# Kernel tuning notes

Hardware: AMD Instinct MI355X
Metric: run time of the kernel (lower is better)

## Reference

```python
import math
import jax
import jax.numpy as jnp
from jax import lax
import numpy as np

D_MODEL = 1024
BATCH = 8
SEQ = 8192
DEPTH = 2

GRID_W = 64
HEAD_DIM = 64
N_BRANCH = 4
BRANCH_W = 512
A_HEADS = 4
A_QK_W = A_HEADS * 2 * HEAD_DIM
A_V_W = A_HEADS * 2 * HEAD_DIM
B_PATTERNS = ((128, 1), (512, 4), (2048, 16))
B_HEADS = 8
B_QBLOCK = 64
B_W = B_HEADS * HEAD_DIM
C_HEADS = 8
C_W = C_HEADS * HEAD_DIM
NA_KH = 8
NA_KW = 16
NA_COLBLOCK = 16
NA_COLSPAN = 32
D_HEADS = 8
D_KV_HEADS = 2
D_Q_W = D_HEADS * HEAD_DIM
D_KV_W = D_KV_HEADS * HEAD_DIM
ROPE_THETA = 10000.0
Q_BLOCK = 128
D_FF = 4 * D_MODEL
GATE_W = N_BRANCH * D_MODEL
IN_W = 2 * A_QK_W + A_V_W + 3 * B_W * 3 + 3 * C_W + D_Q_W + 2 * D_KV_W + GATE_W
EPS = 1e-6
NEG_INF = -1e30
F32 = jnp.float32


def rms_norm(x, g):
    xf = x.astype(F32)
    y = xf * lax.rsqrt(jnp.mean(xf * xf, axis=-1, keepdims=True) + EPS)
    return (y * g.astype(F32)).astype(x.dtype)


def alibi_slopes(n):
    return jnp.asarray(np.array([2.0 ** (-8.0 * (i + 1) / n) for i in range(n)], dtype=np.float32))


def split_cols(x, sizes):
    points, acc = [], 0
    for s in sizes[:-1]:
        acc += s
        points.append(acc)
    return jnp.split(x, points, axis=-1)


def diff_attention(q, k, v, lam, subln_g, out_scale):
    B_, S, H = q.shape[:3]
    nb = S // Q_BLOCK
    slopes = alibi_slopes(H)
    pos = jnp.arange(S)
    scale = HEAD_DIM ** -0.5
    qb = q.reshape(B_, nb, Q_BLOCK, H, 2, HEAD_DIM).transpose(1, 0, 2, 3, 4, 5)

    def block(args):
        i, qi = args
        tq = i * Q_BLOCK + jnp.arange(Q_BLOCK)
        dist = jnp.abs(tq[:, None] - pos[None, :]).astype(F32)
        bias = -slopes[:, None, None] * dist[None]
        s = jnp.einsum('bqhcd,bshcd->bhcqs', qi, k, preferred_element_type=F32) * scale
        p = jax.nn.softmax(s + bias[None, :, None], axis=-1)
        a = p[:, :, 0] - lam * p[:, :, 1]
        return jnp.einsum('bhqs,bshe->bqhe', a.astype(v.dtype), v)

    o = lax.map(block, (jnp.arange(nb), qb))
    o = o.transpose(1, 0, 2, 3, 4).reshape(B_, S, H, 2 * HEAD_DIM)
    o = rms_norm(o, subln_g) * out_scale
    return o.reshape(B_, S, H * 2 * HEAD_DIM)


def dilated_pattern(q, k, v, dil, radius, slopes):
    B_, S, H, Dh = q.shape
    L = S // dil
    nb = -(-L // B_QBLOCK)
    Lp = nb * B_QBLOCK
    pad = Lp - L

    def to_sub(x):
        return x.reshape(B_, L, dil, H, Dh).transpose(0, 2, 1, 3, 4)

    qs = jnp.pad(to_sub(q), ((0, 0), (0, 0), (0, pad), (0, 0), (0, 0)))
    ks = jnp.pad(to_sub(k), ((0, 0), (0, 0), (radius, pad + radius), (0, 0), (0, 0)))
    vs = jnp.pad(to_sub(v), ((0, 0), (0, 0), (radius, pad + radius), (0, 0), (0, 0)))
    span = B_QBLOCK + 2 * radius
    kidx = jnp.arange(nb)[:, None] * B_QBLOCK + jnp.arange(span)[None, :]
    kb = ks[:, :, kidx]
    vb = vs[:, :, kidx]
    qb = qs.reshape(B_, dil, nb, B_QBLOCK, H, Dh)
    qpos = jnp.arange(Lp).reshape(nb, B_QBLOCK)
    kpos = kidx - radius
    rel = kpos[:, None, :] - qpos[:, :, None]
    valid = (jnp.abs(rel) <= radius) & (kpos[:, None, :] >= 0) & (kpos[:, None, :] < L)
    dist = (jnp.abs(rel) * dil).astype(F32)
    bias = -slopes[None, :, None, None] * dist[:, None]
    s = jnp.einsum('bjnqhd,bjnkhd->bjnhqk', qb, kb, preferred_element_type=F32) * (Dh ** -0.5) + bias
    s = jnp.where(valid[:, None], s, NEG_INF)
    m = jnp.max(s, axis=-1)
    p = jnp.exp(s - m[..., None])
    den = jnp.sum(p, axis=-1)
    o = jnp.einsum('bjnhqk,bjnkhd->bjnqhd', p.astype(v.dtype), vb, preferred_element_type=F32)
    o = o / den.transpose(0, 1, 2, 4, 3)[..., None]
    o = o.reshape(B_, dil, Lp, H, Dh)[:, :, :L].transpose(0, 2, 1, 3, 4).reshape(B_, S, H, Dh)

    def back(t):
        t = t.transpose(0, 1, 2, 4, 3).reshape(B_, dil, Lp, H)[:, :, :L]
        return t.transpose(0, 2, 1, 3).reshape(B_, S, H)

    return o, back(m), back(den)


def dilated_mixture(b_qkv):
    B_, S = b_qkv.shape[:2]
    slopes = alibi_slopes(B_HEADS)
    outs, ms, dens = [], [], []
    for g, (window, dil) in enumerate(B_PATTERNS):
        o, m, den = dilated_pattern(b_qkv[:, :, g, 0], b_qkv[:, :, g, 1], b_qkv[:, :, g, 2],
                                    dil, window // (2 * dil), slopes)
        outs.append(o)
        ms.append(m)
        dens.append(den)
    m_star = jnp.max(jnp.stack(ms), axis=0)
    ws = [d * jnp.exp(m - m_star) for d, m in zip(dens, ms)]
    num = ws[0][..., None] * outs[0]
    tot = ws[0]
    for w, o in zip(ws[1:], outs[1:]):
        num = num + w[..., None] * o
        tot = tot + w
    out = num / tot[..., None]
    return out.astype(b_qkv.dtype).reshape(B_, S, B_W)


def neighbourhood_attention(q, k, v, rpb):
    B_, S, H, Dh = q.shape
    rows = S // GRID_W
    kh = min(NA_KH, rows)
    ncb = GRID_W // NA_COLBLOCK
    K = kh * NA_COLSPAN
    qg = q.reshape(B_, rows, GRID_W, H, Dh)
    kg = k.reshape(B_, rows, GRID_W, H, Dh)
    vg = v.reshape(B_, rows, GRID_W, H, Dh)
    qcol = jnp.arange(GRID_W).reshape(ncb, NA_COLBLOCK)
    qstart = jnp.clip(qcol - NA_KW // 2, 0, GRID_W - NA_KW)
    kstart = jnp.clip(jnp.arange(ncb) * NA_COLBLOCK - NA_KW // 2, 0, GRID_W - NA_COLSPAN)
    kcol = kstart[:, None] + jnp.arange(NA_COLSPAN)[None, :]
    col_ok = (kcol[:, None, :] >= qstart[:, :, None]) & (kcol[:, None, :] < qstart[:, :, None] + NA_KW)
    mask = jnp.broadcast_to(col_ok[:, :, None, :], (ncb, NA_COLBLOCK, kh, NA_COLSPAN)).reshape(ncb, NA_COLBLOCK, K)
    col_idx = jnp.clip(kcol[:, None, :] - qcol[:, :, None] + NA_KW - 1, 0, 2 * NA_KW - 2)

    def row_fn(r):
        rs = jnp.clip(r - kh // 2, 0, rows - kh)
        kr = lax.dynamic_slice_in_dim(kg, rs, kh, axis=1)[:, :, kcol]
        vr = lax.dynamic_slice_in_dim(vg, rs, kh, axis=1)[:, :, kcol]
        kr = kr.transpose(0, 2, 1, 3, 4, 5).reshape(B_, ncb, K, H, Dh)
        vr = vr.transpose(0, 2, 1, 3, 4, 5).reshape(B_, ncb, K, H, Dh)
        qr = lax.dynamic_index_in_dim(qg, r, axis=1, keepdims=False).reshape(B_, ncb, NA_COLBLOCK, H, Dh)
        row_idx = rs + jnp.arange(kh) - r + NA_KH - 1
        bias = rpb[:, row_idx[None, None, :, None], col_idx[:, :, None, :]]
        bias = bias.reshape(H, ncb, NA_COLBLOCK, K).astype(F32)
        s = jnp.einsum('bcqhd,bckhd->bhcqk', qr, kr, preferred_element_type=F32) * (Dh ** -0.5) + bias[None]
        s = jnp.where(mask[None, None], s, NEG_INF)
        p = jax.nn.softmax(s, axis=-1)
        o = jnp.einsum('bhcqk,bckhd->bcqhd', p.astype(vr.dtype), vr)
        return o.reshape(B_, GRID_W, H, Dh)

    o = lax.map(row_fn, jnp.arange(rows))
    return o.transpose(1, 0, 2, 3, 4).reshape(B_, S, H * Dh)


def _rotate(x, pos):
    n = x.shape[-1] // 2
    inv = ROPE_THETA ** (-jnp.arange(n, dtype=F32) / n)
    ang = pos.astype(F32)[:, None] * inv[None, :]
    cos = jnp.cos(ang)[None, :, None, :]
    sin = jnp.sin(ang)[None, :, None, :]
    x1, x2 = x[..., :n], x[..., n:]
    return jnp.concatenate([x1 * cos - x2 * sin, x2 * cos + x1 * sin], axis=-1)


def axial_rope(x, row_pos, col_pos):
    xf = x.astype(F32)
    half = x.shape[-1] // 2
    out = jnp.concatenate([_rotate(xf[..., :half], row_pos), _rotate(xf[..., half:], col_pos)], axis=-1)
    return out.astype(x.dtype)


def gqa_attention(q, k, v):
    B_, S, Hq, Dh = q.shape
    Hkv = k.shape[2]
    rep = Hq // Hkv
    nb = S // Q_BLOCK
    qb = q.reshape(B_, nb, Q_BLOCK, Hkv, rep, Dh).transpose(1, 0, 2, 3, 4, 5)

    def block(qi):
        s = jnp.einsum('bqgrd,bsgd->bgrqs', qi, k, preferred_element_type=F32) * (Dh ** -0.5)
        p = jax.nn.softmax(s, axis=-1)
        return jnp.einsum('bgrqs,bsgd->bqgrd', p.astype(v.dtype), v)

    o = lax.map(block, qb)
    return o.transpose(1, 0, 2, 3, 4, 5).reshape(B_, S, Hq * Dh)


def setup_inputs(seed: int = 0) -> dict:
    key = jax.random.key(seed)
    ks = jax.random.split(key, 14)

    def nrm(k, shape, scale):
        return scale * jax.random.normal(k, shape, F32)

    return {
        'x': nrm(ks[0], (BATCH, SEQ, D_MODEL), 1.0),
        'norm_mix': 1.0 + nrm(ks[1], (DEPTH, D_MODEL), 0.05),
        'w_in': nrm(ks[2], (DEPTH, D_MODEL, IN_W), D_MODEL ** -0.5),
        'b_gate': nrm(ks[3], (DEPTH, GATE_W), 0.1),
        'diff_lambda': nrm(ks[4], (DEPTH, 4, HEAD_DIM), 0.1),
        'diff_subln': 1.0 + nrm(ks[5], (DEPTH, 2 * HEAD_DIM), 0.05),
        'na_rpb': nrm(ks[6], (DEPTH, C_HEADS, 2 * NA_KH - 1, 2 * NA_KW - 1), 0.1),
        'qk_norm': 1.0 + nrm(ks[7], (DEPTH, 2, HEAD_DIM), 0.05),
        'w_branch': nrm(ks[8], (DEPTH, N_BRANCH, BRANCH_W, D_MODEL), BRANCH_W ** -0.5),
        'w_out': nrm(ks[9], (DEPTH, D_MODEL, D_MODEL), D_MODEL ** -0.5),
        'norm_ffn': 1.0 + nrm(ks[10], (DEPTH, D_MODEL), 0.05),
        'w_ff1': nrm(ks[11], (DEPTH, D_MODEL, D_FF), D_MODEL ** -0.5),
        'w_ff2': nrm(ks[12], (DEPTH, D_FF, D_MODEL), D_FF ** -0.5),
        'norm_final': 1.0 + nrm(ks[13], (D_MODEL,), 0.05),
    }


def reference(x, norm_mix, w_in, b_gate, diff_lambda, diff_subln, na_rpb, qk_norm, w_branch, w_out,
              norm_ffn, w_ff1, w_ff2, norm_final):
    B_, S, _ = x.shape
    pos = jnp.arange(S)
    row_pos = pos // GRID_W
    col_pos = pos % GRID_W
    sizes = [A_QK_W, A_QK_W, A_V_W, len(B_PATTERNS) * 3 * B_W, C_W, C_W, C_W, D_Q_W, D_KV_W, D_KV_W, GATE_W]
    for l in range(DEPTH):
        h = rms_norm(x, norm_mix[l])
        proj = jnp.einsum('bsd,de->bse', h, w_in[l])
        a_q, a_k, a_v, b_qkv, c_q, c_k, c_v, d_q, d_k, d_v, gate = split_cols(proj, sizes)

        lamp = diff_lambda[l].astype(F32)
        lam_init = 0.8 - 0.6 * math.exp(-0.3 * l)
        lam = jnp.exp(jnp.sum(lamp[0] * lamp[1])) - jnp.exp(jnp.sum(lamp[2] * lamp[3])) + lam_init
        y_a = diff_attention(a_q.reshape(B_, S, A_HEADS, 2, HEAD_DIM), a_k.reshape(B_, S, A_HEADS, 2, HEAD_DIM),
                             a_v.reshape(B_, S, A_HEADS, 2 * HEAD_DIM), lam, diff_subln[l], 1.0 - lam_init)

        y_b = dilated_mixture(b_qkv.reshape(B_, S, len(B_PATTERNS), 3, B_HEADS, HEAD_DIM))

        y_c = neighbourhood_attention(c_q.reshape(B_, S, C_HEADS, HEAD_DIM), c_k.reshape(B_, S, C_HEADS, HEAD_DIM),
                                      c_v.reshape(B_, S, C_HEADS, HEAD_DIM), na_rpb[l])

        qd = axial_rope(rms_norm(d_q.reshape(B_, S, D_HEADS, HEAD_DIM), qk_norm[l, 0]), row_pos, col_pos)
        kd = axial_rope(rms_norm(d_k.reshape(B_, S, D_KV_HEADS, HEAD_DIM), qk_norm[l, 1]), row_pos, col_pos)
        y_d = gqa_attention(qd, kd, d_v.reshape(B_, S, D_KV_HEADS, HEAD_DIM))

# ... rest of the reference not shown
```

## Files before the change

kernel.hip:

```cpp
#include <hip/hip_runtime.h>
#include <hip/hip_cooperative_groups.h>
#include <hip/hip_bf16.h>
#include <cstdio>
#include <cstdint>
#include <cmath>
namespace cg = cooperative_groups;

constexpr int BATCH = 8, SEQ = 8192, DM = 1024, NTOK = BATCH * SEQ, INW = 12544, DFF = 4096, DEPTH = 2;
constexpr int GB = 2, TG = GB * SEQ, NGRP = BATCH / GB;
constexpr float EPS = 1e-6f;
constexpr float LOG2E = 1.4426950408889634f;
constexpr float C2 = 0.125f * LOG2E;
constexpr int COL_AQ = 0, COL_AK = 512, COL_AV = 1024, COL_B = 1536, COL_CQ = 6144, COL_CK = 6656, COL_CV = 7168, COL_DQ = 7680, COL_DK = 8192, COL_DV = 8320, COL_GATE = 8448;
constexpr size_t MiB = 1u << 20;
constexpr size_t WS_WIN = 0, WS_WBR = 49 * MiB, WS_WOUT = 57 * MiB, WS_W1 = 61 * MiB, WS_W2 = 77 * MiB, WS_STAT = 93 * MiB, WS_H = 96 * MiB, WS_ATMP = 128 * MiB,
                 WS_BTMP = 160 * MiB, WS_Y = 208 * MiB, WS_MERGED = 272 * MiB, WS_Z = 304 * MiB, WS_PROJ = 432 * MiB, WS_NRM = 824 * MiB, WS_END = 825 * MiB;
constexpr int LDS_BYTES = 147456, TAB_OFF = 131072;

#define LAS __attribute__((address_space(3)))
typedef unsigned short bf16_t;
typedef short bf16x8 __attribute__((ext_vector_type(8)));
typedef float f32x4 __attribute__((ext_vector_type(4)));
typedef unsigned u32x4 __attribute__((ext_vector_type(4)));
typedef unsigned u32x2 __attribute__((ext_vector_type(2)));

__device__ __forceinline__ unsigned f2bf(float f) { unsigned u = __builtin_bit_cast(unsigned, f); return (u + 0x7fffu + ((u >> 16) & 1u)) >> 16; }
__device__ __forceinline__ unsigned pk2(float lo, float hi) { return f2bf(lo) | (f2bf(hi) << 16); }
__device__ __forceinline__ float bflo(unsigned w) { return __uint_as_float(w << 16); }
__device__ __forceinline__ float bfhi(unsigned w) { return __uint_as_float(w & 0xffff0000u); }
__device__ __forceinline__ float wave_sum(float v) {
#pragma unroll
    for (int o = 1; o < 64; o <<= 1) v += __shfl_xor(v, o);
    return v;
}

namespace pg8 {
constexpr int BM = 256, BK = 64, HALF = 128, HTB = HALF * BK * 2, STAGE_BYTES = 8 * HTB, NXCD = 8, WGM = 8;
__host__ __device__ __forceinline__ int lds_byte(int r, int c) { const int st = (r >> 4) * 2 + (c >> 5), rr = r & 15, cc = c & 31, ob = rr * 64 + cc * 2; return st * 1024 + (ob ^ (((ob >> 9) & 1) << 5)); }
__host__ __device__ __forceinline__ void stage_rc(int b, int& R, int& C) { const int st = b / 1024, sb = b % 1024, swz = sb ^ (((sb >> 9) & 1) << 5); R = (st >> 1) * 16 + swz / 64; C = (st & 1) * 32 + (swz % 64) / 2; }
__host__ __device__ __forceinline__ int perm32(int rho) { const int n = rho >> 4, i = rho & 15; return 8 * (i >> 2) + 4 * n + (i & 3); }

struct Unit { int pm, pn; };
struct Gemm { const bf16_t* A; const bf16_t* Bt; int lda, ldb, K, adiv, astride; };

struct StaticOrder {
    int nM, nN, nwg, G, c;
    __device__ void init(int M, int N, int G_, int c_) { nM = M / BM; nN = N / BM; nwg = nM * nN; G = G_; c = c_; }
    __device__ bool next(int i, Unit& u) const {
        const long L = (long)i * G + c; if (L >= nwg) return false;
        int wgid = (int)L; { const int q = nwg / NXCD, r = nwg % NXCD, xcd = wgid % NXCD, off = wgid / NXCD; wgid = (xcd < r ? xcd * (q + 1) : r * (q + 1) + (xcd - r) * q) + off; }
        const int nig = WGM * nN, gid = wgid / nig, fm = gid * WGM, gsz = (nM - fm) < WGM ? (nM - fm) : WGM;
        u.pm = fm + ((wgid % nig) % gsz); u.pn = (wgid % nig) / gsz; return true;
    }
};

__device__ __forceinline__ unsigned cvt_pk_bf16(float lo, float hi) { unsigned r; asm volatile("v_cvt_pk_bf16_f32 %0, %1, %2" : "=v"(r) : "v"(lo), "v"(hi)); return r; }

template <int MODE> struct Epi {
    bf16_t* O; float* Of; const float* base; const float* bias; int ldc;
    __device__ __forceinline__ void operator()(const f32x4 (&acc)[2][2][4][2], const Unit& u, int wr, int wc, int fr, int fq) const {
        const int row0 = u.pm * BM + wr * 64 + fr, col0 = u.pn * BM + wc * 32 + 8 * fq;
        int kind = 0; float sc = 1.f;
        if (MODE == 0) { const int pn = u.pn; if (pn >= 33) kind = 2; else if (pn < 2 || pn == 6 || pn == 7 || pn == 12 || pn == 13 || pn == 18 || pn == 19 || pn == 24 || pn == 25) sc = C2; }
#pragma unroll
        for (int ai = 0; ai < 2; ++ai)
#pragma unroll
            for (int m = 0; m < 4; ++m) { const size_t roff = (size_t)(row0 + ai * HALF + m * 16) * ldc;
#pragma unroll
                for (int bj = 0; bj < 2; ++bj) { const int col = col0 + bj * HALF; f32x4 v0 = acc[ai][bj][m][0], v1 = acc[ai][bj][m][1];
                    if (MODE == 3) {
                        const f32x4 b0 = *(const f32x4*)(base + roff + col), b1 = *(const f32x4*)(base + roff + col + 4);
                        *(f32x4*)(Of + roff + col) = b0 + v0; *(f32x4*)(Of + roff + col + 4) = b1 + v1;
                    } else {
                        if (MODE == 0) {
                            if (kind == 2) { const f32x4 g0 = *(const f32x4*)(bias + col - COL_GATE), g1 = *(const f32x4*)(bias + col - COL_GATE + 4);
#pragma unroll
                                for (int e = 0; e < 4; ++e) { v0[e] = 1.f / (1.f + __expf(-(v0[e] + g0[e]))); v1[e] = 1.f / (1.f + __expf(-(v1[e] + g1[e]))); } }
                            else { v0 = v0 * sc; v1 = v1 * sc; }
                        }
                        if (MODE == 2) {
#pragma unroll
                            for (int e = 0; e < 4; ++e) { const float a = fmaxf(v0[e], 0.f), b = fmaxf(v1[e], 0.f); v0[e] = a * a; v1[e] = b * b; } }
                        u32x4 w; w.x = cvt_pk_bf16(v0[0], v0[1]); w.y = cvt_pk_bf16(v0[2], v0[3]); w.z = cvt_pk_bf16(v1[0], v1[1]); w.w = cvt_pk_bf16(v1[2], v1[3]);
                        *(u32x4*)(O + roff + col) = w;
                    } } }
    }
};

template <class EpiT>
__device__ __forceinline__ void gemm_phase(LAS unsigned char* lds, const Gemm g, const StaticOrder& S, const EpiT& E) {
    int tid_ = threadIdx.x; asm volatile("" : "+v"(tid_));
    const int tid = tid_, wid = __builtin_amdgcn_readfirstlane(tid >> 6), lane = tid & 63, wr = wid >> 2, wc = wid & 3, fr = lane & 15, fq = lane >> 4;
    const int K = g.K, nt = K / BK;
    unsigned voffA[2], voffB[2];
#pragma unroll
    for (int i = 0; i < 2; ++i) { int R, C; stage_rc(tid * 16 + i * 8192, R, C); const int Rb = (R & ~31) + perm32(R & 31);
        voffA[i] = (unsigned)(R * g.lda + C) * 2u; voffB[i] = (unsigned)(Rb * g.ldb + C) * 2u; }
    const size_t kstep = (size_t)(BK * 2);
    const size_t hA = (size_t)HALF * g.lda * 2, hB = (size_t)HALF * g.ldb * 2;
    const size_t tA = 2 * hA, tB = 2 * hB;
// ... 299 lines not shown
  for (; t + 1 < NT; t += 2) {
    STEP(pB0, pB1, pA0, pA1, t, (t + 3 < NT), (t + 1 < NT), (t + 1 < NT));         ENDW(t);     RESC(); ROT();
    STEP(pA0, pA1, pB0, pB1, t + 1, (t + 4 < NT), (t + 2 < NT), (t + 2 < NT));     ENDW(t + 1); RESC(); ROT();
  }
  STEP(pB0, pB1, pA0, pA1, NT - 1, false, false, false); RESC();
  { float sacc = pB0[0] + pB0[1]; _Pragma("unroll") for (int r = 2; r < 16; ++r) sacc += pB0[r]; _Pragma("unroll") for (int r = 0; r < 16; ++r) sacc += pB1[r]; l_reg += sacc;
    pw0 = (u32x4){PKW(pB0, 0), PKW(pB0, 2), PKW(pB0, 4), PKW(pB0, 6)}; pw1 = (u32x4){PKW(pB0, 8), PKW(pB0, 10), PKW(pB0, 12), PKW(pB0, 14)}; pw2 = (u32x4){PKW(pB1, 0), PKW(pB1, 2), PKW(pB1, 4), PKW(pB1, 6)}; pw3 = (u32x4){PKW(pB1, 8), PKW(pB1, 10), PKW(pB1, 12), PKW(pB1, 14)};
    SBAR(); pv(o, vb0 + sl_cur, PAF(0), PAF(1), PAF(2), PAF(3)); }
  #undef PKW
  #undef PAF
  #undef VFR
  #undef PIN
  #undef MX3
  #undef GAPA
  #undef GAPB
  #undef EX
  #undef VRD
  #undef KRD
  #undef STEP
  #undef ENDW
  { auto rr = __builtin_amdgcn_permlane32_swap(__float_as_uint(l_reg), __float_as_uint(l_reg), false, false); l_reg = __uint_as_float(rr[0]) + __uint_as_float(rr[1]); }
  if (MODE == MB) { if (hi == 0) { float* sp = A_.stat + (wid * QBLK + r32) * A_.ss; sp[0] = mhat; sp[1] = l_reg; } }
  if (hi == 0) wsf[32 + r32] = l_reg; asm volatile("s_waitcnt lgkmcnt(0)" ::: "memory");
  float rli[16];
  #pragma unroll
  for (int r = 0; r < 16; ++r) rli[r] = __builtin_amdgcn_rcpf(wsf[32 + crow(r, hi)]);
  bf16* Ow = A_.O + (wid * QBLK) * A_.os;
  { bf16* stg = (bf16*)(shm + LDS_OST) + wid * 2048;
    #pragma unroll
    for (int r = 0; r < 16; ++r) { const int orow = crow(r, hi);
      #pragma unroll
      for (int d0 = 0; d0 < 2; ++d0) stg[orow * 64 + d0 * 32 + r32] = __float2bfloat16(o[d0][r] * rli[r]); }
    asm volatile("s_waitcnt lgkmcnt(0)" ::: "memory");
    #pragma unroll
    for (int i = 0; i < 4; ++i) { const int row = i * 8 + (lane >> 3), ch = lane & 7; const u32x4 v = *(const u32x4*)(stg + row * 64 + ch * 8); *(u32x4*)(Ow + row * A_.os + ch * 8) = v; } }
  asm volatile("s_waitcnt lgkmcnt(0)\n\ts_barrier" ::: "memory");
  #undef DMA_K
  #undef DMA_V
  #undef TT
  #undef CMASK
  #undef CIN
  #undef NEGM_SET
  #undef START
  #undef RESC
  #undef ROT
}
#undef SBAR
#undef WAIT_BAR
}

__device__ __forceinline__ void transpose_item(const float* W, int K, int N, bf16_t* WT, LAS float* scr, int item, int lane) {
    const int nblk = N / 32, kb = item / nblk, nb = item % nblk, k0 = 64 * kb, n0 = 32 * nb;
#pragma unroll 8
    for (int i = 0; i < 32; ++i) { const int kk = 2 * i + (lane >> 5); scr[kk * 33 + (lane & 31)] = W[(size_t)(k0 + kk) * N + n0 + (lane & 31)]; }
    asm volatile("s_waitcnt lgkmcnt(0)" ::: "memory");
    const int c = lane & 7;
#pragma unroll
    for (int j = 0; j < 4; ++j) { const int n = (lane >> 3) + 8 * j; const LAS float* s = scr + (8 * c) * 33 + n;
        u32x4 o; o.x = pk2(s[0 * 33], s[1 * 33]); o.y = pk2(s[2 * 33], s[3 * 33]); o.z = pk2(s[4 * 33], s[5 * 33]); o.w = pk2(s[6 * 33], s[7 * 33]);
        *(u32x4*)(WT + (size_t)(n0 + n) * K + k0 + 8 * c) = o; }
    asm volatile("s_waitcnt lgkmcnt(0)" ::: "memory");
}
__device__ __forceinline__ void rms_row_bf16(const float* xrow, const float* g, bf16_t* orow, int lane) {
    const f32x4* xr = (const f32x4*)xrow + lane; const f32x4* gr = (const f32x4*)g + lane;
    f32x4 v[4]; float s = 0.f;
#pragma unroll
    for (int j = 0; j < 4; ++j) { v[j] = xr[64 * j]; s += (v[j].x * v[j].x + v[j].y * v[j].y) + (v[j].z * v[j].z + v[j].w * v[j].w); }
    const float rs = rsqrtf(wave_sum(s) * (1.f / DM) + EPS);
    u32x2* o8 = (u32x2*)orow + lane;
#pragma unroll
    for (int j = 0; j < 4; ++j) { const f32x4 gg = gr[64 * j]; u32x2 w; w.x = pk2(v[j].x * rs * gg.x, v[j].y * rs * gg.y); w.y = pk2(v[j].z * rs * gg.z, v[j].w * rs * gg.w); o8[64 * j] = w; }
}
__device__ __forceinline__ void sincos_red(float a, float& s, float& c) {
    const float q = rintf(a * 0.636619772367581f); const int iq = (int)q;
    float r = fmaf(q, -1.5703125f, a); r = fmaf(q, -4.837512969970703125e-4f, r); r = fmaf(q, -7.54978995489188216e-8f, r);
    const float r2 = r * r;
    const float sp = r + r * r2 * (-1.6666654611e-1f + r2 * (8.3321608736e-3f + r2 * (-1.9515295891e-4f)));
    const float cp = 1.0f - 0.5f * r2 + r2 * r2 * (4.166664568298827e-2f + r2 * (-1.388731625493765e-3f + r2 * 2.443315711809948e-5f));
    const int k = iq & 3;
    s = (k == 0) ? sp : (k == 1) ? cp : (k == 2) ? -sp : -cp;
    c = (k == 0) ? cp : (k == 1) ? -sp : (k == 2) ? -cp : sp;
}

struct Args { const float* in[14]; float* out; unsigned char* ws; };

__global__ void __launch_bounds__(512) mk_fwd(Args args) {
    extern __shared__ __attribute__((aligned(16))) unsigned char lds[];
    cg::grid_group grid = cg::this_grid();
    const int tid0 = threadIdx.x, wave = __builtin_amdgcn_readfirstlane(tid0 >> 6);
#define FRESH_LANE() int tid = tid0; asm volatile("" : "+v"(tid)); const int lane = tid & 63
    const int G = gridDim.x, bx = blockIdx.x;
    const int vcu = (G % 8 == 0) ? (bx % 8) * (G / 8) + bx / 8 : bx;
    const int gw = vcu * 8 + wave, NGW = G * 8;
    LAS unsigned char* ldsl = (LAS unsigned char*)lds;
#define ws (args.ws)
#define x_in (args.in[0])
#define norm_mix (args.in[1])
#define w_in (args.in[2])
#define b_gate (args.in[3])
#define diff_lambda (args.in[4])
#define diff_subln (args.in[5])
#define na_rpb (args.in[6])
#define qk_norm (args.in[7])
#define w_branch (args.in[8])
#define w_out (args.in[9])
#define norm_ffn (args.in[10])
#define w_ff1 (args.in[11])
#define w_ff2 (args.in[12])
#define norm_final (args.in[13])
#define xout (args.out)
#define WinT ((bf16_t*)(ws + WS_WIN))
#define WbrT ((bf16_t*)(ws + WS_WBR))
#define WoutT ((bf16_t*)(ws + WS_WOUT))
#define W1T ((bf16_t*)(ws + WS_W1))
#define W2T ((bf16_t*)(ws + WS_W2))
#define STAT ((float*)(ws + WS_STAT))
#define H ((bf16_t*)(ws + WS_H))
#define ATMP ((bf16_t*)(ws + WS_ATMP))
#define BTMP ((bf16_t*)(ws + WS_BTMP))
#define Y ((bf16_t*)(ws + WS_Y))
#define MERGED ((bf16_t*)(ws + WS_MERGED))
#define Z ((bf16_t*)(ws + WS_Z))
#define U ((bf16_t*)(ws + WS_Z))
#define PROJ ((bf16_t*)(ws + WS_PROJ))
#define NRMQ ((unsigned*)(ws + WS_NRM))
#define NRMK ((unsigned*)(ws + WS_NRM) + 1024)

    {
        FRESH_LANE();
        LAS float* scr = (LAS float*)(ldsl + wave * 16384);
        constexpr int I_IN = (DM / 64) * (INW / 32), I_BR = (512 / 64) * (DM / 32), I_OUT = (DM / 64) * (DM / 32), I_1 = (DM / 64) * (DFF / 32), I_2 = (DFF / 64) * (DM / 32);
        constexpr int NITEMS = 2 * I_IN + 8 * I_BR + 2 * I_OUT + 2 * I_1 + 2 * I_2;
        for (int it = gw; it < NITEMS; it += NGW) {
            int r = it;
            if (r < 2 * I_IN) { const int l = r / I_IN; transpose_item(w_in + (size_t)l * DM * INW, DM, INW, WinT + (size_t)l * INW * DM, scr, r % I_IN, lane); continue; } r -= 2 * I_IN;
            if (r < 8 * I_BR) { const int ln = r / I_BR; transpose_item(w_branch + (size_t)ln * 512 * DM, 512, DM, WbrT + (size_t)ln * DM * 512, scr, r % I_BR, lane); continue; } r -= 8 * I_BR;
            if (r < 2 * I_OUT) { const int l = r / I_OUT; transpose_item(w_out + (size_t)l * DM * DM, DM, DM, WoutT + (size_t)l * DM * DM, scr, r % I_OUT, lane); continue; } r -= 2 * I_OUT;
            if (r < 2 * I_1) { const int l = r / I_1; transpose_item(w_ff1 + (size_t)l * DM * DFF, DM, DFF, W1T + (size_t)l * DFF * DM, scr, r % I_1, lane); continue; } r -= 2 * I_1;
            { const int l = r / I_2; transpose_item(w_ff2 + (size_t)l * DFF * DM, DFF, DM, W2T + (size_t)l * DM * DFF, scr, r % I_2, lane); }
        }
        for (int m = gw; m < TG; m += NGW) rms_row_bf16(x_in + (size_t)m * DM, norm_mix, H + (size_t)m * DM, lane);
    }
    grid.sync();

    for (int l = 0; l < DEPTH; ++l) {
        const float lam_init = 0.8f - 0.6f * __expf(-0.3f * (float)l);
        float lam;
        { FRESH_LANE(); const float* lp = diff_lambda + l * 256; const float a = lp[lane] * lp[64 + lane], b = lp[128 + lane] * lp[192 + lane]; lam = expf(wave_sum(a)) - expf(wave_sum(b)) + lam_init; lam = __uint_as_float(__builtin_amdgcn_readfirstlane(__float_as_uint(lam))); }
        const float out_scale = 1.f - lam_init;
        { FRESH_LANE(); LAS float* tab = (LAS float*)(ldsl + TAB_OFF); for (int i = tid; i < 8 * 465; i += 512) tab[i] = na_rpb[l * 8 * 465 + i] * LOG2E; }
        __syncthreads();
        for (int grp = 0; grp < NGRP; ++grp) {
            const size_t tok0 = (size_t)grp * TG;
            const float* xsrc = (l == 0) ? x_in : xout;
            {
                pg8::Gemm g{H, WinT + (size_t)l * INW * DM, DM, DM, DM, 1 << 30, 0}; pg8::StaticOrder S; S.init(TG, INW, G, bx);
                if (bx == 0) { for (int i = tid0; i < 1024 + 16; i += 512) NRMQ[i] = 0u; }
                pg8::Epi<0> E{PROJ, nullptr, nullptr, b_gate + l * 4096, INW};
                pg8::gemm_phase(ldsl, g, S, E);
            }
            grid.sync();
            {
                FRESH_LANE();
                const float inv = exp2f(-(float)(lane & 15) * 0.8304820237218406f);
                const float gq = qk_norm[l * 128 + lane], gk = qk_norm[l * 128 + 64 + lane];
                const int per = (TG + NGW - 1) / NGW;
                float mq = 0.f, mk = 0.f; int cu = -1;
                for (int i = 0; i < per; ++i) {
                    const int m = gw * per + i; if (m >= TG) break;
                    if ((m >> 8) != cu) { if (cu >= 0 && (lane & 7) == 0) { atomicMax(NRMQ + cu * 8 + (lane >> 3), __float_as_uint(mq)); atomicMax(NRMK + (cu >> 5) * 8 + (lane >> 3), __float_as_uint(mk)); } cu = m >> 8; mq = 0.f; mk = 0.f; }
                    const int s = (int)((tok0 + m) % SEQ); const float pos = (float)((lane < 32) ? (s >> 6) : (s & 63));
                    float sn, cs; sincos_red(pos * inv, sn, cs);
                    { const bf16_t* ar = PROJ + (size_t)m * INW; const u32x4 qv = *(const u32x4*)(ar + COL_AQ + lane * 8), kv = *(const u32x4*)(ar + COL_AK + lane * 8);
                      float nq = 0.f, nk = 0.f;
#pragma unroll
                      for (int e = 0; e < 4; ++e) { nq += bflo(qv[e]) * bflo(qv[e]) + bfhi(qv[e]) * bfhi(qv[e]); nk += bflo(kv[e]) * bflo(kv[e]) + bfhi(kv[e]) * bfhi(kv[e]); }
                      nq += __shfl_xor(nq, 1); nk += __shfl_xor(nk, 1); nq += __shfl_xor(nq, 2); nk += __shfl_xor(nk, 2); nq += __shfl_xor(nq, 4); nk += __shfl_xor(nk, 4);
                      mq = fmaxf(mq, sqrtf(nq)); mk = fmaxf(mk, sqrtf(nk)); }
                    bf16_t* row = PROJ + (size_t)m * INW + COL_DQ;
#pragma unroll
                    for (int hd = 0; hd < 10; ++hd) {
                        const float v = __uint_as_float((unsigned)row[hd * 64 + lane] << 16);
                        const float rn = rsqrtf(wave_sum(v * v) * (1.f / 64.f) + EPS);
                        const float y = v * rn * (hd < 8 ? gq : gk);
                        const float p = __shfl_xor(y, 16);
                        float o = ((lane >> 4) & 1) ? (y * cs + p * sn) : (y * cs - p * sn);
                        if (hd < 8) o *= C2;
                        row[hd * 64 + lane] = (bf16_t)f2bf(o);
                    }
                }
                if (cu >= 0 && (lane & 7) == 0) { atomicMax(NRMQ + cu * 8 + (lane >> 3), __float_as_uint(mq)); atomicMax(NRMK + (cu >> 5) * 8 + (lane >> 3), __float_as_uint(mk)); }
            }
            grid.sync();
            {
                using namespace attn_body;
                char* shm = (char*)lds;
                for (int u = vcu; u < GB * 24 * 32; u += G) {
                    const int si = u >> 8, sx = (u >> 5) & 7, qb = u & 31; int bb, k;
                    if (si < 4) { const int j = si * 8 + sx; bb = j >> 4; k = 8 + (j & 15); } else { bb = sx >> 2; k = (si - 4) * 4 + (sx & 3); }
                    const size_t tb = (size_t)bb * SEQ;
                    AttnArgs a{}; a.qs = INW; a.ks = INW; a.NT = 128; a.tlo = 0; a.thi = 127;
                    if (k < 16) { const int hh = k >> 2, comp = (k >> 1) & 1, vh = k & 1;
                        a.Q = (const bf16*)(PROJ + (tb + qb * 256) * INW + COL_AQ + hh * 128 + comp * 64); a.K = (const bf16*)(PROJ + tb * INW + COL_AK + hh * 128 + comp * 64);
                        a.V = (const bf16*)(PROJ + tb * INW + COL_AV + hh * 128 + vh * 64); a.O = (bf16*)(ATMP + (tb + qb * 256) * 1024 + (hh * 2 + comp) * 128 + vh * 64); a.os = 1024;
                        a.s2 = exp2f(-2.f * (float)(hh + 1)) * LOG2E;
                        const float Bs = __uint_as_float(NRMQ[(bb * 32 + qb) * 8 + hh * 2 + comp]) * __uint_as_float(NRMK[bb * 8 + hh * 2 + comp]) * 1.02f + 0.25f;
                        const float dlim = fminf((150.f + 2.f * Bs) / a.s2, 1.0e6f), q0f = (float)(qb * 256);
                        int tlo = max(0, (int)floorf((q0f - 63.f - dlim) * (1.f / 64.f))), thi = min(127, (int)ceilf((q0f + 255.f + dlim) * (1.f / 64.f)));
                        if (((thi - tlo + 1) & 1) != 0) { if (tlo > 0) --tlo; else ++thi; }
                        tlo = __builtin_amdgcn_readfirstlane(tlo); thi = __builtin_amdgcn_readfirstlane(thi);
                        a.K += (size_t)tlo * 64 * INW; a.V += (size_t)tlo * 64 * INW; a.q0 = qb * 256 - 64 * tlo; a.NT = thi - tlo + 1;
                        attn_unit<MA, 8>(a, shm);
                    } else { const int h = k - 16;
                        a.Q = (const bf16*)(PROJ + (tb + qb * 256) * INW + COL_DQ + h * 64); a.K = (const bf16*)(PROJ + tb * INW + COL_DK + (h >> 2) * 64);
                        a.V = (const bf16*)(PROJ + tb * INW + COL_DV + (h >> 2) * 64); a.O = (bf16*)(Y + (tb + qb * 256) * 2048 + 1536 + h * 64); a.os = 2048;
                        attn_unit<MD, 8>(a, shm);
                    }
                }
                for (int u = vcu; u < GB * 24 * 32; u += G) {
                    const int sg = u >> 5, blk = u & 31, bb = sg / 24, k = sg % 24, gp = k >> 3, h = k & 7, dsh = 2 * gp, dil = 1 << dsh;
                    const int nblk = 32 >> dsh, res = blk / nblk, i0 = (blk % nblk) * 256, L = SEQ >> dsh;
                    const long tq = (long)bb * SEQ + res + (long)i0 * dil, tk = (long)bb * SEQ + res + (long)(i0 - 64) * dil;
                    AttnArgs a{}; a.qs = dil * INW; a.ks = dil * INW; a.os = dil * 1536; a.NT = 6; a.tlo = (i0 == 0) ? 1 : 0; a.thi = (i0 + 256 == L) ? 4 : 5;
                    const int cq = COL_B + gp * 1536 + h * 64;
                    a.Q = (const bf16*)(PROJ + tq * INW + cq); a.K = (const bf16*)(PROJ + tk * INW + cq + 512); a.V = (const bf16*)(PROJ + tk * INW + cq + 1024);
                    a.O = (bf16*)(BTMP + tq * 1536 + gp * 512 + h * 64);
                    a.s2 = exp2f(-(float)(h + 1)) * (float)dil * LOG2E; a.stat = STAT + (tq * 24 + gp * 8 + h) * 2; a.ss = dil * 48;
                    attn_unit<MB, 8>(a, shm);
                }
                for (int u = vcu; u < GB * 8 * 32; u += G) {
                    const int sg = u >> 5, qb = u & 31, bb = sg >> 3, h = sg & 7, r0 = 4 * qb, kb = min(max(r0 - 4, 0), 116); const size_t tb = (size_t)bb * SEQ;
                    AttnArgs a{}; a.qs = INW; a.ks = INW; a.os = 2048; a.NT = 12; a.tlo = 0; a.thi = 11; a.q0 = r0; a.kb = kb;
                    a.Q = (const bf16*)(PROJ + (tb + r0 * 64) * INW + COL_CQ + h * 64); a.K = (const bf16*)(PROJ + (tb + kb * 64) * INW + COL_CK + h * 64);
                    a.V = (const bf16*)(PROJ + (tb + kb * 64) * INW + COL_CV + h * 64); a.O = (bf16*)(Y + (tb + r0 * 64) * 2048 + 1024 + h * 64);
                    a.tab = (lds_fptr)((lds_cptr)shm + TAB_OFF) + h * 465;
                    attn_unit<MC, 8>(a, shm);
                }
            }
            grid.sync();
            {
                FRESH_LANE();
                const float g0 = diff_subln[l * 128 + 2 * lane], g1 = diff_subln[l * 128 + 2 * lane + 1];
                for (int m = gw; m < TG; m += NGW) {
                    const unsigned* at = (const unsigned*)(ATMP + (size_t)m * 1024); unsigned* yr = (unsigned*)(Y + (size_t)m * 2048);
#pragma unroll
                    for (int hh = 0; hh < 4; ++hh) {
                        const unsigned w0 = at[(hh * 2) * 64 + lane], w1 = at[(hh * 2 + 1) * 64 + lane];
                        const float d0 = bflo(w0) - lam * bflo(w1), d1 = bfhi(w0) - lam * bfhi(w1);
                        const float rn = rsqrtf(wave_sum(d0 * d0 + d1 * d1) * (1.f / 128.f) + EPS) * out_scale;
                        yr[hh * 64 + lane] = pk2(d0 * rn * g0, d1 * rn * g1);
                    }
                    const int h = lane >> 3, d8 = (lane & 7) * 8;
                    const float* st = STAT + (size_t)m * 48 + h * 2;
                    const float m0 = st[0], l0 = st[1], m1 = st[16], l1 = st[17], m2 = st[32], l2 = st[33];
                    const float ms = fmaxf(m0, fmaxf(m1, m2));
                    const float w0 = l0 * exp2f(m0 - ms), w1 = l1 * exp2f(m1 - ms), w2 = l2 * exp2f(m2 - ms); const float inv = 1.f / (w0 + w1 + w2);
                    const bf16_t* bt = BTMP + (size_t)m * 1536 + h * 64 + d8;
                    const u32x4 a0 = *(const u32x4*)bt, a1 = *(const u32x4*)(bt + 512), a2 = *(const u32x4*)(bt + 1024);
                    u32x4 o;
#pragma unroll
                    for (int e = 0; e < 4; ++e) { const float lo = (w0 * bflo(a0[e]) + w1 * bflo(a1[e]) + w2 * bflo(a2[e])) * inv, hi = (w0 * bfhi(a0[e]) + w1 * bfhi(a1[e]) + w2 * bfhi(a2[e])) * inv; o[e] = pk2(lo, hi); }
                    *(u32x4*)(Y + (size_t)m * 2048 + 512 + h * 64 + d8) = o;
                }
            }
            grid.sync();
            {
                pg8::Gemm g{Y, WbrT + (size_t)l * 4096 * 512, 2048, 512, 512, 4, 512}; pg8::StaticOrder S; S.init(TG, 4096, G, bx);
                pg8::Epi<1> E{Z, nullptr, nullptr, nullptr, 4096};
                pg8::gemm_phase(ldsl, g, S, E);
            }
            grid.sync();
            { FRESH_LANE();
            for (int m = gw; m < TG; m += NGW) {
                const bf16_t* gr = PROJ + (size_t)m * INW + COL_GATE; const bf16_t* zr = Z + (size_t)m * 4096;
#pragma unroll
                for (int j = 0; j < 2; ++j) { const int c = lane * 8 + j * 512; float acc[8] = {0.f, 0.f, 0.f, 0.f, 0.f, 0.f, 0.f, 0.f};
#pragma unroll
                    for (int n = 0; n < 4; ++n) { const u32x4 gv = *(const u32x4*)(gr + n * 1024 + c), zv = *(const u32x4*)(zr + n * 1024 + c);
#pragma unroll
                        for (int e = 0; e < 4; ++e) { acc[2 * e] += bflo(gv[e]) * bflo(zv[e]); acc[2 * e + 1] += bfhi(gv[e]) * bfhi(zv[e]); } }
                    u32x4 o; o.x = pk2(acc[0], acc[1]); o.y = pk2(acc[2], acc[3]); o.z = pk2(acc[4], acc[5]); o.w = pk2(acc[6], acc[7]);
                    *(u32x4*)(MERGED + (size_t)m * DM + c) = o; }
            } }
            grid.sync();
            {
                pg8::Gemm g{MERGED, WoutT + (size_t)l * DM * DM, DM, DM, DM, 1 << 30, 0}; pg8::StaticOrder S; S.init(TG, DM, G, bx);
                pg8::Epi<3> E{nullptr, xout + tok0 * DM, xsrc + tok0 * DM, nullptr, DM};
                pg8::gemm_phase(ldsl, g, S, E);
            }
            grid.sync();
            { FRESH_LANE(); for (int m = gw; m < TG; m += NGW) rms_row_bf16(xout + (tok0 + m) * DM, norm_ffn + l * DM, H + (size_t)m * DM, lane); }
            grid.sync();
            {
                pg8::Gemm g{H, W1T + (size_t)l * DFF * DM, DM, DM, DM, 1 << 30, 0}; pg8::StaticOrder S; S.init(TG, DFF, G, bx);
                pg8::Epi<2> E{U, nullptr, nullptr, nullptr, DFF};
                pg8::gemm_phase(ldsl, g, S, E);
            }
            grid.sync();
            {
                pg8::Gemm g{U, W2T + (size_t)l * DM * DFF, DFF, DFF, DFF, 1 << 30, 0}; pg8::StaticOrder S; S.init(TG, DM, G, bx);
                pg8::Epi<3> E{nullptr, xout + tok0 * DM, xout + tok0 * DM, nullptr, DM};
                pg8::gemm_phase(ldsl, g, S, E);
            }
            {
                const int ng = grp + 1, nl = (ng == NGRP) ? l + 1 : l, ngrp = (ng == NGRP) ? 0 : ng;
                if (nl < DEPTH) {
                    if (nl != l) grid.sync();
                    FRESH_LANE(); const float* xs = (nl == 0) ? x_in : xout; const size_t nt0 = (size_t)ngrp * TG;
                    for (int m = gw; m < TG; m += NGW) rms_row_bf16(xs + (nt0 + m) * DM, norm_mix + nl * DM, H + (size_t)m * DM, lane);
                }
            }
            grid.sync();
        }
    }
    FRESH_LANE();
    for (int m = gw; m < NTOK; m += NGW) {
        f32x4* o = (f32x4*)(xout + (size_t)m * DM) + lane; const f32x4* g4 = (const f32x4*)norm_final + lane;
        f32x4 v[4]; float s = 0.f;
#pragma unroll
        for (int j = 0; j < 4; ++j) { v[j] = o[64 * j]; s += (v[j].x * v[j].x + v[j].y * v[j].y) + (v[j].z * v[j].z + v[j].w * v[j].w); }
        const float r = rsqrtf(wave_sum(s) * (1.f / DM) + EPS);
#pragma unroll
        for (int j = 0; j < 4; ++j) { const f32x4 g = g4[64 * j]; o[64 * j] = (f32x4){v[j].x * r * g.x, v[j].y * r * g.y, v[j].z * r * g.z, v[j].w * r * g.w}; }
    }
}

#undef ws
#undef x_in
#undef norm_mix
#undef w_in
#undef b_gate
#undef diff_lambda
#undef diff_subln
#undef na_rpb
#undef qk_norm
#undef w_branch
#undef w_out
#undef norm_ffn
#undef w_ff1
#undef w_ff2
#undef norm_final
#undef xout
#undef WinT
#undef WbrT
#undef WoutT
#undef W1T
#undef W2T
#undef STAT
#undef H
#undef ATMP
#undef BTMP
#undef Y
#undef MERGED
#undef Z
#undef U
#undef PROJ
#undef NRMQ
#undef NRMK

extern "C" void kernel_launch(void* const* d_in, const int* in_sizes, int n_in, void* d_out, int out_size, void* d_ws, size_t ws_size, hipStream_t stream) {
    static int grid_blocks = 0;
    if (!grid_blocks) {
        int dev = 0, cus = 0, per_cu = 0;
        (void)hipGetDevice(&dev);
        (void)hipDeviceGetAttribute(&cus, hipDeviceAttributeMultiprocessorCount, dev);
        (void)hipFuncSetAttribute((const void*)mk_fwd, hipFuncAttributeMaxDynamicSharedMemorySize, LDS_BYTES);
        (void)hipOccupancyMaxActiveBlocksPerMultiprocessor(&per_cu, (const void*)mk_fwd, 512, LDS_BYTES);
        if (per_cu < 1) per_cu = 1;
        grid_blocks = cus * per_cu;
        if (ws_size < WS_END || n_in != 14) { fprintf(stderr, "kernel_launch: workspace %zu < %zu or n_in %d != 14\n", ws_size, (size_t)WS_END, n_in); grid_blocks = -1; }
    }
    if (grid_blocks < 0) return;
    Args a{};
    for (int i = 0; i < 14; ++i) a.in[i] = (const float*)d_in[i];
    a.out = (float*)d_out; a.ws = (unsigned char*)d_ws;
    void* kargs[] = {&a};
    hipError_t e = hipLaunchCooperativeKernel((const void*)mk_fwd, dim3(grid_blocks), dim3(512), kargs, LDS_BYTES, stream);
    if (e != hipSuccess) fprintf(stderr, "cooperative launch failed: %s (grid %d)\n", hipGetErrorString(e), grid_blocks);
}
```

Measured before the change: 17.20 ms.

## Replace cooperative grid.sync with hierarchical per-XCD atomic barrier

Swaps every grid-wide cooperative sync inside the layer loop for a custom two-level barrier. Blocks first count arrivals per XCD, then one leader per XCD joins a top-level counter, which cuts cross-die atomic traffic on each of the many phase boundaries. The barrier state lives in workspace and is cleared by a memset before each launch. It relies on explicit fences and adds a spin timeout, which risks silent desynchronisation if the timeout fires or the XCC id read behaves unexpectedly.

```diff
diff --git a/kernel.hip b/kernel.hip
--- a/kernel.hip
+++ b/kernel.hip
@@ -14,8 +14,8 @@
 constexpr int COL_AQ = 0, COL_AK = 512, COL_AV = 1024, COL_B = 1536, COL_CQ = 6144, COL_CK = 6656, COL_CV = 7168, COL_DQ = 7680, COL_DK = 8192, COL_DV = 8320, COL_GATE = 8448;
 constexpr size_t MiB = 1u << 20;
 constexpr size_t WS_WIN = 0, WS_WBR = 49 * MiB, WS_WOUT = 57 * MiB, WS_W1 = 61 * MiB, WS_W2 = 77 * MiB, WS_STAT = 93 * MiB, WS_H = 96 * MiB, WS_ATMP = 128 * MiB,
-                 WS_BTMP = 160 * MiB, WS_Y = 208 * MiB, WS_MERGED = 272 * MiB, WS_Z = 304 * MiB, WS_PROJ = 432 * MiB, WS_NRM = 824 * MiB, WS_END = 825 * MiB;
-constexpr int LDS_BYTES = 147456, TAB_OFF = 131072;
+                 WS_BTMP = 160 * MiB, WS_Y = 208 * MiB, WS_MERGED = 272 * MiB, WS_Z = 304 * MiB, WS_PROJ = 432 * MiB, WS_NRM = 824 * MiB, WS_BAR = 824 * MiB + 512 * 1024, WS_END = 825 * MiB;
+constexpr int LDS_BYTES = 147456, TAB_OFF = 131072, MISC_OFF = 147072;
 
 #define LAS __attribute__((address_space(3)))
 typedef unsigned short bf16_t;
@@ -481,6 +481,75 @@
     c = (k == 0) ? cp : (k == 1) ? -sp : (k == 2) ? -cp : sp;
 }
 
+#define XB_TMO      128
+#define XB_XCNT(j)  (256  + 64 * (j))
+#define XB_XSUB(j)  (1280 + 64 * (j))
+#define XB_XGEN(j)  (2304 + 64 * (j))
+#define XB_TOP      3328
+#define XB_TOPGEN   3392
+#define XCD_BAR_WORDS 3456
+#define XB_SPIN_CAP (1u << 18)
+
+__device__ __forceinline__ unsigned xb_ld(unsigned* p)              { return __hip_atomic_load(p, __ATOMIC_RELAXED, __HIP_MEMORY_SCOPE_AGENT); }
+__device__ __forceinline__ unsigned xb_add(unsigned* p, unsigned v) { return __hip_atomic_fetch_add(p, v, __ATOMIC_RELAXED, __HIP_MEMORY_SCOPE_AGENT); }
+__device__ __forceinline__ unsigned xb_xcc_id() { return (unsigned)__builtin_amdgcn_s_getreg((3 << 11) | 20) & 0xFu; }
+#define XB_SPIN(cond, bar) do { unsigned _sp = 0; while (cond) { __builtin_amdgcn_s_sleep(1); \
+    if ((++_sp & 255u) == 0u) { if (xb_ld(&(bar)[XB_TMO])) break; if (_sp > XB_SPIN_CAP) { atomicAdd(&(bar)[XB_TMO], 1u); break; } } } } while (0)
+
+struct XcdBarrier {
+    unsigned* bar; unsigned x;
+    volatile LAS unsigned* st;
+};
+
+__device__ __forceinline__ XcdBarrier xcd_barrier_post(unsigned* bar, volatile LAS unsigned* st) {
+    XcdBarrier b; b.bar = bar; b.x = xb_xcc_id(); b.st = st;
+    if (threadIdx.x == 0) (void)xb_add(&bar[XB_XCNT(b.x)], 1u);
+    return b;
+}
+__device__ __forceinline__ void xcd_barrier_complete(unsigned* bar, unsigned x, unsigned& nloc, unsigned& nx) {
+    const unsigned G = gridDim.x * gridDim.y * gridDim.z;
+    unsigned sum, cnt, mine, sp = 0u;
+    for (;;) {
+        sum = 0u; cnt = 0u; mine = 0u;
+#pragma unroll
+        for (unsigned j = 0; j < 16; ++j) { const unsigned c = xb_ld(&bar[XB_XCNT(j)]); sum += c; cnt += (c > 0u) ? 1u : 0u; mine = (j == x) ? c : mine; }
+        if (sum == G) break;
+        __builtin_amdgcn_s_sleep(1);
+        if ((++sp & 255u) == 0u) { if (xb_ld(&bar[XB_TMO])) break; if (sp > XB_SPIN_CAP) { atomicAdd(&bar[XB_TMO], 1u); break; } }
+    }
+    nloc = mine > 0u ? mine : 1u; nx = cnt > 0u ? cnt : 1u;
+}
+
+__device__ __forceinline__ void xcd_barrier(const XcdBarrier& b) {
+    asm volatile("s_waitcnt vmcnt(0)" ::: "memory");
+    __syncthreads();
+    if (threadIdx.x == 0) {
+        unsigned* bar = b.bar;
+        __builtin_amdgcn_s_waitcnt(0);
+        unsigned nloc = b.st[0], nx = b.st[1];
+        if (nloc == 0u) { xcd_barrier_complete(bar, b.x, nloc, nx); b.st[0] = nloc; b.st[1] = nx; }
+        const unsigned old = xb_add(&bar[XB_XSUB(b.x)], 1u);
+        const unsigned gen = old / nloc;
+        if (old + 1u == (gen + 1u) * nloc) {
+            __builtin_amdgcn_fence(__ATOMIC_RELEASE, "agent");
+            asm volatile("s_waitcnt vmcnt(0)" ::: "memory");
+            const unsigned og = xb_add(&bar[XB_TOP], 1u);
+            const unsigned tg = og / nx;
+            if (og + 1u == (tg + 1u) * nx) xb_add(&bar[XB_TOPGEN], 1u);
+            else XB_SPIN(xb_ld(&bar[XB_TOPGEN]) == tg, bar);
+            __builtin_amdgcn_fence(__ATOMIC_ACQUIRE, "agent");
+            xb_add(&bar[XB_XGEN(b.x)], 1u);
+            asm volatile("s_waitcnt vmcnt(0)" ::: "memory");
+        } else {
+            XB_SPIN(xb_ld(&bar[XB_XGEN(b.x)]) == gen, bar);
+            __builtin_amdgcn_fence(__ATOMIC_ACQUIRE, "agent");
+            asm volatile("s_waitcnt vmcnt(0)" ::: "memory");
+        }
+    }
+    __syncthreads();
+}
+
+
 struct Args { const float* in[14]; float* out; unsigned char* ws; };
 
 __global__ void __launch_bounds__(512) mk_fwd(Args args) {
@@ -492,6 +561,9 @@
     const int vcu = (G % 8 == 0) ? (bx % 8) * (G / 8) + bx / 8 : bx;
     const int gw = vcu * 8 + wave, NGW = G * 8;
     LAS unsigned char* ldsl = (LAS unsigned char*)lds;
+    if (tid0 < 8) ((LAS unsigned*)(ldsl + MISC_OFF))[tid0] = 0u;
+    __syncthreads();
+    const XcdBarrier xbar = xcd_barrier_post((unsigned*)(args.ws + WS_BAR), (volatile LAS unsigned*)(ldsl + MISC_OFF));
 #define ws (args.ws)
 #define x_in (args.in[0])
 #define norm_mix (args.in[1])
@@ -558,7 +630,7 @@
                 pg8::Epi<0> E{PROJ, nullptr, nullptr, b_gate + l * 4096, INW};
                 pg8::gemm_phase(ldsl, g, S, E);
             }
-            grid.sync();
+            xcd_barrier(xbar);
             {
                 FRESH_LANE();
                 const float inv = exp2f(-(float)(lane & 15) * 0.8304820237218406f);
@@ -590,7 +662,7 @@
                 }
                 if (cu >= 0 && (lane & 7) == 0) { atomicMax(NRMQ + cu * 8 + (lane >> 3), __float_as_uint(mq)); atomicMax(NRMK + (cu >> 5) * 8 + (lane >> 3), __float_as_uint(mk)); }
             }
-            grid.sync();
+            xcd_barrier(xbar);
             {
                 using namespace attn_body;
                 char* shm = (char*)lds;
@@ -636,7 +708,7 @@
                     attn_unit<MC, 8>(a, shm);
                 }
             }
-            grid.sync();
+            xcd_barrier(xbar);
             {
                 FRESH_LANE();
                 const float g0 = diff_subln[l * 128 + 2 * lane], g1 = diff_subln[l * 128 + 2 * lane + 1];
@@ -662,13 +734,13 @@
                     *(u32x4*)(Y + (size_t)m * 2048 + 512 + h * 64 + d8) = o;
                 }
             }
-            grid.sync();
+            xcd_barrier(xbar);
             {
                 pg8::Gemm g{Y, WbrT + (size_t)l * 4096 * 512, 2048, 512, 512, 4, 512}; pg8::StaticOrder S; S.init(TG, 4096, G, bx);
                 pg8::Epi<1> E{Z, nullptr, nullptr, nullptr, 4096};
                 pg8::gemm_phase(ldsl, g, S, E);
             }
-            grid.sync();
+            xcd_barrier(xbar);
             { FRESH_LANE();
             for (int m = gw; m < TG; m += NGW) {
                 const bf16_t* gr = PROJ + (size_t)m * INW + COL_GATE; const bf16_t* zr = Z + (size_t)m * 4096;
@@ -681,21 +753,21 @@
                     u32x4 o; o.x = pk2(acc[0], acc[1]); o.y = pk2(acc[2], acc[3]); o.z = pk2(acc[4], acc[5]); o.w = pk2(acc[6], acc[7]);
                     *(u32x4*)(MERGED + (size_t)m * DM + c) = o; }
             } }
-            grid.sync();
+            xcd_barrier(xbar);
             {
                 pg8::Gemm g{MERGED, WoutT + (size_t)l * DM * DM, DM, DM, DM, 1 << 30, 0}; pg8::StaticOrder S; S.init(TG, DM, G, bx);
                 pg8::Epi<3> E{nullptr, xout + tok0 * DM, xsrc + tok0 * DM, nullptr, DM};
                 pg8::gemm_phase(ldsl, g, S, E);
             }
-            grid.sync();
+            xcd_barrier(xbar);
             { FRESH_LANE(); for (int m = gw; m < TG; m += NGW) rms_row_bf16(xout + (tok0 + m) * DM, norm_ffn + l * DM, H + (size_t)m * DM, lane); }
-            grid.sync();
+            xcd_barrier(xbar);
             {
                 pg8::Gemm g{H, W1T + (size_t)l * DFF * DM, DM, DM, DM, 1 << 30, 0}; pg8::StaticOrder S; S.init(TG, DFF, G, bx);
                 pg8::Epi<2> E{U, nullptr, nullptr, nullptr, DFF};
                 pg8::gemm_phase(ldsl, g, S, E);
             }
-            grid.sync();
+            xcd_barrier(xbar);
             {
                 pg8::Gemm g{U, W2T + (size_t)l * DM * DFF, DFF, DFF, DFF, 1 << 30, 0}; pg8::StaticOrder S; S.init(TG, DM, G, bx);
                 pg8::Epi<3> E{nullptr, xout + tok0 * DM, xout + tok0 * DM, nullptr, DM};
@@ -704,12 +776,12 @@
             {
                 const int ng = grp + 1, nl = (ng == NGRP) ? l + 1 : l, ngrp = (ng == NGRP) ? 0 : ng;
                 if (nl < DEPTH) {
-                    if (nl != l) grid.sync();
+                    if (nl != l) xcd_barrier(xbar);
                     FRESH_LANE(); const float* xs = (nl == 0) ? x_in : xout; const size_t nt0 = (size_t)ngrp * TG;
                     for (int m = gw; m < TG; m += NGW) rms_row_bf16(xs + (nt0 + m) * DM, norm_mix + nl * DM, H + (size_t)m * DM, lane);
                 }
             }
-            grid.sync();
+            xcd_barrier(xbar);
         }
     }
     FRESH_LANE();
@@ -770,6 +842,7 @@
         if (ws_size < WS_END || n_in != 14) { fprintf(stderr, "kernel_launch: workspace %zu < %zu or n_in %d != 14\n", ws_size, (size_t)WS_END, n_in); grid_blocks = -1; }
     }
     if (grid_blocks < 0) return;
+    (void)hipMemsetAsync((char*)d_ws + WS_BAR, 0, 16384, stream);
     Args a{};
     for (int i = 0; i < 14; ++i) a.in[i] = (const float*)d_in[i];
     a.out = (float*)d_out; a.ws = (unsigned char*)d_ws;
```

Result: faster. 16.03 ms (-6.8%).
